# Kernel optimization log

Hardware: AMD Instinct MI355X
Metric: run time of the kernel (lower is better)

The kernel has to match this reference:

```python
import math
import jax, jax.numpy as jnp
from jax import lax
import numpy as np

D_MODEL = 1024
BATCH = 2
SEQ = 8192
DEPTH = 1
DEC_BATCH = 128
DEC_SEQ = 4
PAST_LEN = 2048
PAGE_SIZE = 128

H_M = 4
DH_M = 128
W_M = H_M * DH_M
CHUNK = 64
F_BIAS_LO = 3.0
F_BIAS_HI = 6.0
H_D = 4
DQK_D = 64
DV_D = 2 * DQK_D
W_D = H_D * DV_D
Q_BLOCK = 128
D_FF = 2816
CONV_W = 3
EPS = 1e-6
IN_SIZES = (W_M, W_M, W_M, W_M, 2 * H_M, H_D * 2 * DQK_D, H_D * 2 * DQK_D, W_D, D_MODEL, D_MODEL)
D_IN = 4 * W_M + 2 * H_M + 2 * H_D * 2 * DQK_D + W_D + 2 * D_MODEL


def rms_norm(x, g):
    xf = x.astype(jnp.float32)
    y = xf * lax.rsqrt(jnp.mean(xf * xf, axis=-1, keepdims=True) + EPS)
    return (y * g.astype(jnp.float32)).astype(x.dtype)


def adaln_terms(c, w_ada, b_ada):
    ada = jnp.einsum('bd,de->be', c, w_ada) + b_ada
    return jnp.split(ada[:, None, :], 6, axis=-1)


def split_columns(z):
    offsets = np.cumsum(np.array(IN_SIZES))[:-1].tolist()
    return jnp.split(z, offsets, axis=-1)


def chunk_len(t):
    return CHUNK if t % CHUNK == 0 else t


def mlstm_scan(q, k, v, i_raw, logf, C0, n0, m0):
    B, T, H, Dh = q.shape
    L = chunk_len(T)
    nc = T // L

    def to_chunks(a):
        return jnp.moveaxis(a.reshape((B, nc, L) + a.shape[2:]), 1, 0)

    causal = jnp.tril(jnp.ones((L, L), dtype=bool))[None, :, :, None]

    def step(carry, blk):
        C, n, m = carry
        qb, kb, vb, ib, fb = blk
        F = jnp.cumsum(fb, axis=1)
        a = ib - F
        m_t = F + jnp.maximum(m[:, None, :], lax.cummax(a, axis=1))
        logD = jnp.where(causal, F[:, :, None, :] + a[:, None, :, :] - m_t[:, :, None, :], -jnp.inf)
        s = jnp.einsum('bthd,bshd->btsh', qb, kb) * jnp.exp(logD)
        inter = jnp.exp(F + m[:, None, :] - m_t)
        num = jnp.einsum('btsh,bshv->bthv', s, vb) + inter[..., None] * jnp.einsum('bhvd,bthd->bthv', C, qb)
        den = jnp.sum(s, axis=2) + inter * jnp.einsum('bhd,bthd->bth', n, qb)
        h = num / jnp.maximum(jnp.abs(den), jnp.exp(-m_t))[..., None]
        m_end = m_t[:, -1]
        F_end = F[:, -1]
        w_end = jnp.exp(F_end[:, None, :] + a - m_end[:, None, :])
        decay = jnp.exp(F_end + m - m_end)
        C_new = decay[..., None, None] * C + jnp.einsum('bsh,bshv,bshd->bhvd', w_end, vb, kb)
        n_new = decay[..., None] * n + jnp.einsum('bsh,bshd->bhd', w_end, kb)
        return (C_new, n_new, m_end), h

    blocks = (to_chunks(q), to_chunks(k), to_chunks(v), to_chunks(i_raw), to_chunks(logf))
    (C, n, m), hs = lax.scan(step, (C0, n0, m0), blocks)
    return jnp.moveaxis(hs, 0, 1).reshape(B, T, H, Dh), C, n, m


def mlstm_branch(mq, mk, mv, mo, mif, b_if, g_norm, C0, n0, m0):
    B, T, _ = mq.shape
    f32 = jnp.float32
    q = mq.astype(f32).reshape(B, T, H_M, DH_M)
    k = mk.astype(f32).reshape(B, T, H_M, DH_M) * (DH_M ** -0.5)
    v = mv.astype(f32).reshape(B, T, H_M, DH_M)
    gates = mif.astype(f32) + b_if.astype(f32)
    i_raw = gates[..., :H_M]
    logf = jax.nn.log_sigmoid(gates[..., H_M:])
    h, C, n, m = mlstm_scan(q, k, v, i_raw, logf, C0.astype(f32), n0.astype(f32), m0.astype(f32))
    h = rms_norm(h, g_norm.reshape(H_M, DH_M)).astype(mq.dtype)
    out = jax.nn.sigmoid(mo) * h.reshape(B, T, W_M)
    return out, C, n, m


def diff_attend(q1, q2, k1, k2, v, mask, lam):
    scale = DQK_D ** -0.5
    s1 = jnp.einsum('bqhd,bkhd->bhqk', q1, k1).astype(jnp.float32) * scale
    s2 = jnp.einsum('bqhd,bkhd->bhqk', q2, k2).astype(jnp.float32) * scale
    s1 = jnp.where(mask, s1, -jnp.inf)
    s2 = jnp.where(mask, s2, -jnp.inf)
    a = jax.nn.softmax(s1, axis=-1) - lam * jax.nn.softmax(s2, axis=-1)
    return jnp.einsum('bhqk,bkhv->bqhv', a.astype(v.dtype), v)


def diff_branch(dq, dk, dv, lq1, lk1, lq2, lk2, g_norm, lam_init, past_k, past_v):
    B, T, _ = dq.shape
    f32 = jnp.float32
    q = dq.reshape(B, T, H_D, 2 * DQK_D)
    k_rows = dk.reshape(B, T, H_D, 2 * DQK_D)
    v_rows = dv.reshape(B, T, H_D, DV_D)
    lam = (jnp.exp(jnp.sum(lq1.astype(f32) * lk1.astype(f32)))
           - jnp.exp(jnp.sum(lq2.astype(f32) * lk2.astype(f32))) + lam_init)
    q1, q2 = q[..., :DQK_D], q[..., DQK_D:]
    if past_k is None:
        k1, k2 = k_rows[..., :DQK_D], k_rows[..., DQK_D:]
        nb = T // Q_BLOCK
        key_pos = jnp.arange(T)

        def block(args):
            bi, qb1, qb2 = args
            q_pos = bi * Q_BLOCK + jnp.arange(Q_BLOCK)
            return diff_attend(qb1, qb2, k1, k2, v_rows, key_pos[None, :] <= q_pos[:, None], lam)

        def to_blocks(a):
            return jnp.moveaxis(a.reshape(B, nb, Q_BLOCK, H_D, DQK_D), 1, 0)

        o = lax.map(block, (jnp.arange(nb), to_blocks(q1), to_blocks(q2)))
        o = jnp.moveaxis(o, 0, 1).reshape(B, T, H_D, DV_D)
    else:
        past_len = past_k.shape[1]
        k_all = jnp.concatenate([past_k.astype(k_rows.dtype), k_rows], axis=1)
        v_all = jnp.concatenate([past_v.astype(v_rows.dtype), v_rows], axis=1)
        mask = jnp.arange(past_len + T)[None, :] <= past_len + jnp.arange(T)[:, None]
        o = diff_attend(q1, q2, k_all[..., :DQK_D], k_all[..., DQK_D:], v_all, mask, lam)
    o = rms_norm(o, g_norm.reshape(H_D, DV_D)) * (1.0 - lam_init)
    return o.reshape(B, T, W_D), k_rows, v_rows


def conv_ffn(h, w_up, conv_w, conv_b, w_down, conv_state):
    T = h.shape[1]
    u = jnp.einsum('btd,df->btf', h, w_up)
    a, b = u[..., :D_FF], u[..., D_FF:]
    a_ext = jnp.concatenate([conv_state.astype(a.dtype), a], axis=1)
    conv = conv_b
    for j in range(CONV_W):
        conv = conv + conv_w[j] * a_ext[:, j:j + T]
    out = jnp.einsum('btf,fd->btd', jax.nn.gelu(conv, approximate=True) * b, w_down)
    return out, a_ext[:, -(CONV_W - 1):]


def layer_forward(x, c, p, lam_init, past_k, past_v, C0, n0, m0, conv0):
    shift1, scale1, gate1, shift2, scale2, gate2 = adaln_terms(c, p['w_ada'], p['b_ada'])
    h = rms_norm(x, p['g_pre_mix']) * (1.0 + scale1) + shift1
    z = jnp.einsum('btd,de->bte', h, p['w_in'])
    mq, mk, mv, mo, mif, dq, dk, dv, gm, gd = split_columns(z)
    hm, C, n, m = mlstm_branch(mq, mk, mv, mo, mif, p['b_if'], p['g_mlstm'], C0, n0, m0)
    hd, k_rows, v_rows = diff_branch(dq, dk, dv, p['lq1'], p['lk1'], p['lq2'], p['lk2'],
                                     p['g_diff'], lam_init, past_k, past_v)
    merged = (jax.nn.sigmoid(gm) * jnp.einsum('btw,wd->btd', hm, p['w_proj_m'])
              + jax.nn.sigmoid(gd) * jnp.einsum('btw,wd->btd', hd, p['w_proj_d']))
    y = jnp.einsum('btd,de->bte', merged, p['w_out'])
    x = x + gate1 * rms_norm(y, p['g_post_mix'])
    h2 = rms_norm(x, p['g_pre_ffn']) * (1.0 + scale2) + shift2
    f, conv_new = conv_ffn(h2, p['w_up'], p['conv_w'], p['conv_b'], p['w_down'], conv0)
    x = x + gate2 * rms_norm(f, p['g_post_ffn'])
    return x, k_rows, v_rows, C, n, m, conv_new


def setup_inputs(seed: int = 0) -> dict:
    key = jax.random.key(seed)
    ks = jax.random.split(key, 40)
    n_pages = PAST_LEN // PAGE_SIZE
    n_used = DEC_BATCH * n_pages
    n_pool = (n_used * 5) // 4

    def nrm(k, shape, scale=1.0):
        return scale * jax.random.normal(k, shape, jnp.float32)

    def gain(k, shape):
        return 1.0 + 0.05 * jax.random.normal(k, shape, jnp.float32)

    page_table = jax.random.permutation(ks[6], n_pool)[:n_used].reshape(DEC_BATCH, n_pages).astype(jnp.int32)
    f_bias = jnp.broadcast_to(jnp.linspace(F_BIAS_LO, F_BIAS_HI, H_M, dtype=jnp.float32), (DEPTH, H_M))
    b_if = jnp.concatenate([nrm(ks[16], (DEPTH, H_M), 0.1), f_bias + nrm(ks[17], (DEPTH, H_M), 0.1)], axis=-1)
    return {
        'x_prompt': nrm(ks[0], (BATCH, SEQ, D_MODEL)),
        'x_sample': nrm(ks[1], (DEC_BATCH, DEC_SEQ, D_MODEL)),
        'c_prompt': nrm(ks[2], (BATCH, D_MODEL)),
        'c_sample': nrm(ks[3], (DEC_BATCH, D_MODEL)),
        'cache_k': nrm(ks[4], (DEPTH, n_pool, PAGE_SIZE, H_D, 2 * DQK_D)),
        'cache_v': nrm(ks[5], (DEPTH, n_pool, PAGE_SIZE, H_D, DV_D)),
        'page_table': page_table,
        'state_C': nrm(ks[7], (DEPTH, DEC_BATCH, H_M, DH_M, DH_M), 0.1),
        'state_n': nrm(ks[8], (DEPTH, DEC_BATCH, H_M, DH_M), 0.1),
        'state_m': jax.random.uniform(ks[9], (DEPTH, DEC_BATCH, H_M), jnp.float32, 0.0, 4.0),
        'state_conv': nrm(ks[10], (DEPTH, DEC_BATCH, CONV_W - 1, D_FF)),
        'w_ada': nrm(ks[11], (DEPTH, D_MODEL, 6 * D_MODEL), 0.5 * D_MODEL ** -0.5),
        'b_ada': nrm(ks[12], (DEPTH, 6 * D_MODEL), 0.01),
        'g_pre_mix': gain(ks[13], (DEPTH, D_MODEL)),
        'g_post_mix': gain(ks[14], (DEPTH, D_MODEL)),
        'w_in': nrm(ks[15], (DEPTH, D_MODEL, D_IN), D_MODEL ** -0.5),
        'b_if': b_if,
        'g_mlstm': gain(ks[18], (DEPTH, W_M)),
        'lambda_q1': nrm(ks[19], (DEPTH, DQK_D), 0.1),
        'lambda_k1': nrm(ks[20], (DEPTH, DQK_D), 0.1),
        'lambda_q2': nrm(ks[21], (DEPTH, DQK_D), 0.1),
        'lambda_k2': nrm(ks[22], (DEPTH, DQK_D), 0.1),
        'g_diff': gain(ks[23], (DEPTH, W_D)),
        'w_proj_m': nrm(ks[24], (DEPTH, W_M, D_MODEL), W_M ** -0.5),
        'w_proj_d': nrm(ks[25], (DEPTH, W_D, D_MODEL), W_D ** -0.5),
        'w_out': nrm(ks[26], (DEPTH, D_MODEL, D_MODEL), D_MODEL ** -0.5),
        'g_pre_ffn': gain(ks[27], (DEPTH, D_MODEL)),
        'g_post_ffn': gain(ks[28], (DEPTH, D_MODEL)),
        'w_up': nrm(ks[29], (DEPTH, D_MODEL, 2 * D_FF), D_MODEL ** -0.5),
        'conv_w': nrm(ks[30], (DEPTH, CONV_W, D_FF), CONV_W ** -0.5),
        'conv_b': nrm(ks[31], (DEPTH, D_FF), 0.01),
        'w_down': nrm(ks[32], (DEPTH, D_FF, D_MODEL), D_FF ** -0.5),
    }


def reference(x_prompt, x_sample, c_prompt, c_sample, cache_k, cache_v, page_table,
              state_C, state_n, state_m, state_conv, w_ada, b_ada, g_pre_mix, g_post_mix,
              w_in, b_if, g_mlstm, lambda_q1, lambda_k1, lambda_q2, lambda_k2, g_diff,
              w_proj_m, w_proj_d, w_out, g_pre_ffn, g_post_ffn, w_up, conv_w, conv_b, w_down):
    f32 = jnp.float32
    B = x_prompt.shape[0]
    n_seq, n_pages = page_table.shape
    page = cache_k.shape[2]
    xp, xs = x_prompt, x_sample
# ... rest of the reference not shown
```

## Files before the change

### kernel.hip

```cpp
#include <hip/hip_runtime.h>
#include <cstdio>
#include <cstdint>

#define LAS __attribute__((address_space(3)))
#define GAS __attribute__((address_space(1)))
typedef unsigned short bf16_t;
typedef short bf16x8 __attribute__((ext_vector_type(8)));
typedef short s16x4 __attribute__((ext_vector_type(4)));
typedef short v4i16_t __attribute__((ext_vector_type(4)));
typedef float f32x2 __attribute__((ext_vector_type(2)));
typedef float f32x4 __attribute__((ext_vector_type(4)));
typedef float f32x16 __attribute__((ext_vector_type(16)));
typedef unsigned u32x2 __attribute__((ext_vector_type(2)));
typedef unsigned u32x4 __attribute__((ext_vector_type(4)));
typedef __bf16 bf16x2_t __attribute__((ext_vector_type(2)));
typedef GAS unsigned gu32;

constexpr int DM = 1024, TP = 8192, MP = 16384, MS = 512, MT = MP + MS;
constexpr int NSEQ = 128, TS = 4, NPAGES = 16, PAGE = 128, PAST = 2048;
constexpr int DIN = 5640, ZP = 5632, DFF = 2816;
constexpr int ZQ = 0, ZK = 512, ZV = 1024, ZO = 1536, ZDQ = 2048, ZDK = 2560, ZDV = 3072, ZGM = 3584, ZGD = 4608;
constexpr float EPS = 1e-6f, LAM_INIT = 0.2f, LOG2E = 1.4426950408889634f;
constexpr float QSCALE = 0.125f * LOG2E;
constexpr float KSCALE = 0.08838834764831845f;
// ... 327 lines not shown
#pragma unroll
            for (int ks = 0; ks < 8; ++ks) { f32x4 a = *(const f32x4*)(cr + 128 * w + 16 * ks + 8 * h), b = *(const f32x4*)(cr + 128 * w + 16 * ks + 8 * h + 4);
                if (R >= 130) { a = (f32x4){0.f, 0.f, 0.f, 0.f}; b = a; }
                acc = MFMA32(pack8(a, b), bw[ks], acc); }
#pragma unroll
            for (int i = 0; i < 16; ++i) part[(w * 32 + crow(i, h)) * 32 + r] = acc[i];
            WG_BAR();
#pragma unroll
            for (int k = 0; k < 2; ++k) { const int idx = F.tid + 512 * k, row = idx >> 5, col = idx & 31; float s = 0.f;
#pragma unroll
                for (int ww = 0; ww < 8; ++ww) s += part[(ww * 32 + row) * 32 + col];
                const int Rr = 32 * rt + row; if (Rr < 130) FP_ADA[(size_t)Rr * 6144 + n0 + col] = s + FP_b_ada[n0 + col]; }
            WG_BAR();
        }
    }
}
__device__ __forceinline__ int crow_of(int m) { return m < MP ? (m >> 13) : 2 + ((m - MP) >> 2); }
__device__ __forceinline__ const float* xrow_of(const Frame& F, int m) { return m < MP ? FP_x_prompt + (size_t)m * DM : FP_x_sample + (size_t)(m - MP) * DM; }
__device__ __forceinline__ void p1_norm_gates(const Frame& F) {
    LAS float* wg = (LAS float*)F.lds;
    for (int i = F.tid; i < 8192; i += NTHR) { const int k = i >> 3, g = i & 7; wg[g * 1024 + k] = FP_w_in[(size_t)k * DIN + 2048 + g]; }
    WG_BAR();
    const int lane = F.lane, gw = F.vcu * NWAVES + F.wave, NGW = F.G * NWAVES;
    f32x4 gp[4];
#pragma unroll
    for (int j = 0; j < 4; ++j) gp[j] = *(const f32x4*)(FP_g_pre_mix + 4 * lane + 256 * j);
    for (int m = gw; m < MT; m += NGW) {
        const float* xr = xrow_of(F, m); const float* ada = FP_ADA + (size_t)crow_of(m) * 6144;
        f32x4 v[4]; float ss = 0.f;
#pragma unroll
        for (int j = 0; j < 4; ++j) { v[j] = *(const f32x4*)(xr + 4 * lane + 256 * j); ss += (v[j].x * v[j].x + v[j].y * v[j].y) + (v[j].z * v[j].z + v[j].w * v[j].w); }
        const float rs = rsqrtf(wave_sum(ss) * (1.f / DM) + EPS);
        float gd[8];
#pragma unroll
        for (int g = 0; g < 8; ++g) gd[g] = 0.f;
#pragma unroll
        for (int j = 0; j < 4; ++j) { const f32x4 sh = *(const f32x4*)(ada + 4 * lane + 256 * j), sc = *(const f32x4*)(ada + 1024 + 4 * lane + 256 * j);
            f32x4 hv = (v[j] * rs * gp[j]) * (sc + 1.f) + sh; v[j] = hv;
#pragma unroll
            for (int g = 0; g < 8; ++g) { const f32x4 wv = *(const LAS f32x4*)(wg + g * 1024 + 4 * lane + 256 * j); gd[g] += (hv.x * wv.x + hv.y * wv.y) + (hv.z * wv.z + hv.w * wv.w); }
            u32x2 o; o.x = pk2(hv.x, hv.y); o.y = pk2(hv.z, hv.w); *(u32x2*)(FP_H1 + (size_t)m * DM + 4 * lane + 256 * j) = o; }
#pragma unroll
        for (int g = 0; g < 8; ++g) gd[g] = wave_sum(gd[g]);
        if (lane == 0) { const f32x4 bi = *(const f32x4*)FP_b_if, bf = *(const f32x4*)(FP_b_if + 4);
            *(f32x4*)(FP_IG + (size_t)m * 4) = (f32x4){gd[0] + bi.x, gd[1] + bi.y, gd[2] + bi.z, gd[3] + bi.w};
            *(f32x4*)(FP_LF + (size_t)m * 4) = (f32x4){log_sigmoid(gd[4] + bf.x), log_sigmoid(gd[5] + bf.y), log_sigmoid(gd[6] + bf.z), log_sigmoid(gd[7] + bf.w)}; }
    }
}
struct EpiZ {
    bf16_t* Z; float* out;
    __device__ __forceinline__ void st8(int row, int col, f32x4 v0, f32x4 v1) const {
        const int pn = col >> 8; const float sc = (pn == 2 || pn == 3) ? KSCALE : ((pn == 8 || pn == 9) ? QSCALE : 1.f);
        if (pn >= 10 && pn < 14) { const int kv = pn >= 12; const int c = col - (kv ? ZDV : ZDK);
            float* o = row < MP ? out + (kv ? OFF_VP : OFF_KP) + (size_t)row * 512 + c : out + (kv ? OFF_VS : OFF_KS) + (size_t)(row - MP) * 512 + c;
            *(f32x4*)o = v0; *(f32x4*)(o + 4) = v1; }
        *(bf16x8*)(Z + (size_t)row * ZP + col) = pack8(v0 * sc, v1 * sc);
    }
};
struct EpiPM {
    const bf16_t* Z; bf16_t* MG;
    __device__ __forceinline__ void st4(int row, int col, f32x4 v) const {
// ... 128 lines not shown
      for (int t = 0; t < 4; ++t) { ps[t] += __shfl_xor(ps[t], 1); ps[t] += __shfl_xor(ps[t], 2); if (dq == 0) numI[t * 128 + vrow] = ps[t]; } }
    WG_BAR();
    { const int t = tid >> 7, v = tid & 127;
      const float it = gl[12 + t], mtt = gl[16 + t];
      float num = it * numI[tid], den = it * nq[t];
#pragma unroll
      for (int s = 0; s < 4; ++s) { const float sv = Sm[t * 4 + s]; num += sv * vs[s * 128 + v]; den += sv; }
      const float hval = num / fmaxf(fabsf(den), __expf(-mtt));
      const float ssw = wave_sum(hval * hval); if (lane == 0) red[wid] = ssw;
      WG_BAR();
      const float rms = rsqrtf((red[2 * t] + red[2 * t + 1]) * (1.f / 128.f) + EPS);
      const float mo = bf2f(FP_Z[(size_t)(mrow + t) * ZP + ZO + h * 128 + v]);
      FP_HM[(size_t)(mrow + t) * 512 + h * 128 + v] = f2bf(hval * rms * FP_g_mlstm[h * 128 + v] * sigmoidf_(mo));
      if (tid < 128) { const float n0v = FP_state_n[(size_t)u * 128 + tid]; float nn = decay * n0v;
          nn += wend0 * ks[tid] + wend1 * ks[128 + tid] + wend2 * ks[256 + tid] + wend3 * ks[384 + tid];
          FP_out[OFF_NS + (size_t)u * 128 + tid] = nn; }
      if (tid == 0) FP_out[OFF_MS + u] = m_end; }
    WG_BAR();
}
__device__ __forceinline__ void mlstm_scan_item(const Frame& F, int item) {
    const int bh = item >> 5, j = item & 31, e = 512 * j + F.tid; const bool nthr = (j == 0 && F.tid < 128);
    float C = 0.f, m = 0.f, nacc = 0.f;
    const float* Ub = FP_U + (size_t)bh * 128 * 16384 + e; bf16_t* Cp = FP_CPREV + (size_t)bh * 128 * 16384 + e;
    for (int c0 = 0; c0 < 128; c0 += 8) {
        float uu[8], un[8];
#pragma unroll
        for (int i = 0; i < 8; ++i) { uu[i] = Ub[(size_t)(c0 + i) * 16384]; un[i] = nthr ? FP_NU[(size_t)(bh * 128 + c0 + i) * 128 + F.tid] : 0.f; }
#pragma unroll
        for (int i = 0; i < 8; ++i) { const int c = c0 + i; const float fs = FP_ST[2 * (bh * 128 + c)], ml = FP_ST[2 * (bh * 128 + c) + 1];
            Cp[(size_t)c * 16384] = f2bf(C);
            if (nthr) FP_NPREV[(size_t)(bh * 128 + c) * 128 + F.tid] = nacc;
            if (j == 0 && F.tid == 0) FP_MPREV[bh * 128 + c] = m;
            const float mn = fs + fmaxf(m, ml), dec = __expf(fs + m - mn), sc = __expf(fs + ml - mn);
            C = dec * C + sc * uu[i]; nacc = dec * nacc + sc * un[i]; m = mn; }
    }
    FP_out[OFF_CP + (size_t)bh * 16384 + e] = C;
    if (nthr) FP_out[OFF_NP + bh * 128 + F.tid] = nacc;
    if (j == 0 && F.tid == 0) FP_out[OFF_MP + bh] = m;
}
__device__ __forceinline__ void mlstm_C_unit(const Frame& F, int u) {
    const int bh = u >> 7, c = u & 127, b = bh >> 2, h = bh & 3, m0 = b * TP + c * 64;
    const int tid = F.tid, lane = F.lane, wid = F.wave, r32 = lane & 31, hi = lane >> 5;
    LAS unsigned char* Vt = F.lds; LAS float* Fa = (LAS float*)(F.lds + 20480); LAS float* aa = Fa + 64; LAS float* Aa = aa + 64; LAS float* dqp = Aa + 64;   LAS float* ssq = dqp + 512;
    if (wid == 0) {
        const float lf = FP_LF[(size_t)(m0 + lane) * 4 + h], ig = FP_IG[(size_t)(m0 + lane) * 4 + h];
        const float Fc = wave_scan_sum(lf, lane), a = ig - Fc, Ac = wave_scan_max(a, lane);
        Fa[lane] = Fc; aa[lane] = a; Aa[lane] = Ac;
    }
#pragma unroll
    for (int i = 0; i < 2; ++i) { const int idx = tid + 512 * i, row = idx >> 4, ch = idx & 15;
        *(LAS u32x4*)(Vt + row * VROW + ch * 16) = *(const u32x4*)(FP_Z + (size_t)(m0 + row) * ZP + ZV + h * 128 + ch * 8); }
    { const int t = tid & 63, part = tid >> 6; const bf16_t* qp = FP_Z + (size_t)(m0 + t) * ZP + ZQ + h * 128 + 16 * part; const float* np = FP_NPREV + (size_t)u * 128 + 16 * part;
// ... 229 lines not shown
#pragma unroll
            for (int s = 0; s < 4; ++s) { const u32x2 vv = *(const u32x2*)(FP_Z + (size_t)(mrow + s) * ZP + ZDV + h * 128 + 4 * l5);
                const f32x4 vf = {bflo(vv.x), bfhi(vv.x), bflo(vv.y), bfhi(vv.y)};
#pragma unroll
                for (int c = 0; c < 8; ++c) { const float pp = (hh == 0) ? Sbuf[c * SB_P + PAST + s] : 0.f; acc[c] += vf * pp; } }
        }
#pragma unroll
        for (int c = 0; c < 8; ++c) { acc[c].x += __shfl_xor(acc[c].x, 32); acc[c].y += __shfl_xor(acc[c].y, 32); acc[c].z += __shfl_xor(acc[c].z, 32); acc[c].w += __shfl_xor(acc[c].w, 32);
            if (hh == 0) *(LAS f32x4*)(part + (wid * 8 + c) * 128 + 4 * l5) = acc[c]; }
    }
    WG_BAR();
    { const int t = tid >> 7, v = tid & 127; float o1 = 0.f, o2 = 0.f;
#pragma unroll
      for (int w = 0; w < 8; ++w) { o1 += part[(w * 8 + t) * 128 + v]; o2 += part[(w * 8 + 4 + t) * 128 + v]; }
      const float ov = o1 * rlv[t] - lam * o2 * rlv[4 + t];
      const float ssw = wave_sum(ov * ov); if (lane == 0) red[wid] = ssw;
      WG_BAR();
      const float rms = rsqrtf((red[2 * t] + red[2 * t + 1]) * (1.f / 128.f) + EPS) * (1.f - LAM_INIT);
      FP_HD[(size_t)(mrow + t) * 512 + h * 128 + v] = f2bf(ov * rms * FP_g_diff[h * 128 + v]); }
    WG_BAR();
}
__device__ __forceinline__ void rows_post_mix(const Frame& F) {
    const int lane = F.lane, gw = F.vcu * NWAVES + F.wave, NGW = F.G * NWAVES;
    for (int m = gw; m < MT; m += NGW) {
        const float* xr = xrow_of(F, m); const float* ada = FP_ADA + (size_t)crow_of(m) * 6144; const float* yr = FP_Y + (size_t)m * DM;
        f32x4 y[4], x1[4]; float ss = 0.f;
#pragma unroll
        for (int j = 0; j < 4; ++j) { y[j] = *(const f32x4*)(yr + 4 * lane + 256 * j); ss += (y[j].x * y[j].x + y[j].y * y[j].y) + (y[j].z * y[j].z + y[j].w * y[j].w); }
        const float rs = rsqrtf(wave_sum(ss) * (1.f / DM) + EPS); float s1 = 0.f;
#pragma unroll
        for (int j = 0; j < 4; ++j) { const int c = 4 * lane + 256 * j; const f32x4 xv = *(const f32x4*)(xr + c), gp = *(const f32x4*)(FP_g_post_mix + c), g1 = *(const f32x4*)(ada + 2048 + c);
            x1[j] = xv + g1 * (y[j] * rs * gp); *(f32x4*)(FP_out + OFF_Y + (size_t)m * DM + c) = x1[j];
            s1 += (x1[j].x * x1[j].x + x1[j].y * x1[j].y) + (x1[j].z * x1[j].z + x1[j].w * x1[j].w); }
        const float r1 = rsqrtf(wave_sum(s1) * (1.f / DM) + EPS);
#pragma unroll
        for (int j = 0; j < 4; ++j) { const int c = 4 * lane + 256 * j; const f32x4 gf = *(const f32x4*)(FP_g_pre_ffn + c), sh = *(const f32x4*)(ada + 3072 + c), sc = *(const f32x4*)(ada + 4096 + c);
            const f32x4 hv = (x1[j] * r1 * gf) * (sc + 1.f) + sh; u32x2 o; o.x = pk2(hv.x, hv.y); o.y = pk2(hv.z, hv.w); *(u32x2*)(FP_H1 + (size_t)m * DM + c) = o; }
    }
}
__device__ __forceinline__ void rows_final(const Frame& F) {
    const int lane = F.lane, gw = F.vcu * NWAVES + F.wave, NGW = F.G * NWAVES;
    for (int m = gw; m < MT; m += NGW) {
        const float* ada = FP_ADA + (size_t)crow_of(m) * 6144; const float* yr = FP_Y + (size_t)m * DM; float* orow = FP_out + OFF_Y + (size_t)m * DM;
        f32x4 y[4]; float ss = 0.f;
#pragma unroll
        for (int j = 0; j < 4; ++j) { y[j] = *(const f32x4*)(yr + 4 * lane + 256 * j); ss += (y[j].x * y[j].x + y[j].y * y[j].y) + (y[j].z * y[j].z + y[j].w * y[j].w); }
        const float rs = rsqrtf(wave_sum(ss) * (1.f / DM) + EPS);
#pragma unroll
        for (int j = 0; j < 4; ++j) { const int c = 4 * lane + 256 * j; const f32x4 xv = *(const f32x4*)(orow + c), gp = *(const f32x4*)(FP_g_post_ffn + c), g2 = *(const f32x4*)(ada + 5120 + c);
            *(f32x4*)(orow + c) = xv + g2 * (y[j] * rs * gp); }
    }
}
__device__ __forceinline__ float gelu_tanh(float x) { const float u = 1.5957691216057308f * (x + 0.044715f * x * x * x); return x * __builtin_amdgcn_rcpf(1.f + __builtin_amdgcn_exp2f(-u * LOG2E)); }
__device__ __forceinline__ void geglu_phase(const Frame& F) {
    const size_t NIT = (size_t)MT * 352; const size_t stride = (size_t)F.G * NTHR;
    for (size_t it = (size_t)F.vcu * NTHR + F.tid; it < NIT; it += stride) {
        const int m = (int)(it / 352), ch = (int)(it % 352), f0 = 8 * ch;
        f32x4 a0, a1, p10, p11, p20, p21, b0, b1;
        unpack8(*(const u32x4*)(FP_UA + (size_t)m * DFF + f0), a0, a1); unpack8(*(const u32x4*)(FP_UB + (size_t)m * DFF + f0), b0, b1);
        const f32x4 z4 = {0.f, 0.f, 0.f, 0.f};
        if (m < MP) { const int t = m & (TP - 1);
            if (t >= 1) unpack8(*(const u32x4*)(FP_UA + (size_t)(m - 1) * DFF + f0), p10, p11); else { p10 = z4; p11 = z4; }
            if (t >= 2) unpack8(*(const u32x4*)(FP_UA + (size_t)(m - 2) * DFF + f0), p20, p21); else { p20 = z4; p21 = z4; }
        } else { const int t = (m - MP) & 3, n = (m - MP) >> 2; const float* st = FP_state_conv + (size_t)n * 2 * DFF + f0;
            if (t >= 1) unpack8(*(const u32x4*)(FP_UA + (size_t)(m - 1) * DFF + f0), p10, p11); else { p10 = *(const f32x4*)(st + DFF); p11 = *(const f32x4*)(st + DFF + 4); }
            if (t >= 2) unpack8(*(const u32x4*)(FP_UA + (size_t)(m - 2) * DFF + f0), p20, p21);
            else if (t == 1) { p20 = *(const f32x4*)(st + DFF); p21 = *(const f32x4*)(st + DFF + 4); } else { p20 = *(const f32x4*)st; p21 = *(const f32x4*)(st + 4); } }
        const f32x4 w00 = *(const f32x4*)(FP_conv_w + f0), w01 = *(const f32x4*)(FP_conv_w + f0 + 4), w10 = *(const f32x4*)(FP_conv_w + DFF + f0), w11 = *(const f32x4*)(FP_conv_w + DFF + f0 + 4),
                    w20 = *(const f32x4*)(FP_conv_w + 2 * DFF + f0), w21 = *(const f32x4*)(FP_conv_w + 2 * DFF + f0 + 4), cb0 = *(const f32x4*)(FP_conv_b + f0), cb1 = *(const f32x4*)(FP_conv_b + f0 + 4);
        f32x4 c0 = cb0 + w00 * p20 + w10 * p10 + w20 * a0, c1 = cb1 + w01 * p21 + w11 * p11 + w21 * a1;
        c0.x = gelu_tanh(c0.x) * b0.x; c0.y = gelu_tanh(c0.y) * b0.y; c0.z = gelu_tanh(c0.z) * b0.z; c0.w = gelu_tanh(c0.w) * b0.w;
        c1.x = gelu_tanh(c1.x) * b1.x; c1.y = gelu_tanh(c1.y) * b1.y; c1.z = gelu_tanh(c1.z) * b1.z; c1.w = gelu_tanh(c1.w) * b1.w;
        *(bf16x8*)(FP_GB + (size_t)m * DFF + f0) = pack8(c0, c1);
    }
}

constexpr int NPHASE = 15;
__global__ void __launch_bounds__(NTHR, 2) fwd_kernel(Args args) {
    extern __shared__ __attribute__((aligned(16))) unsigned char lds_raw[];
    Frame F;
    F.lds = (LAS unsigned char*)lds_raw;
    F.tid = threadIdx.x; F.lane = F.tid & 63; F.wave = __builtin_amdgcn_readfirstlane(F.tid >> 6);
    F.G = gridDim.x; { const int bx = blockIdx.x; F.vcu = (F.G % 8 == 0) ? (bx % 8) * (F.G / 8) + bx / 8 : bx; }
    F.a = &args; unsigned char* ws = args.ws;
    volatile LAS unsigned* MISC = (volatile LAS unsigned*)(F.lds + MISC_OFF);
    for (int u = F.tid; u < (LDS_BYTES - RING_BYTES) / 4; u += NTHR) ((LAS unsigned*)(F.lds + RING_BYTES))[u] = 0u;
    __syncthreads();
    const int lo = args.ph_lo, hi = args.ph_hi;
    const bool multi = (hi - lo) > 1;
    XcdBarrier bar; bar.bar = (unsigned*)(ws + WS_CTL) + CW_BAR; bar.x = 0; bar.st = nullptr;
    if (multi) bar = xcd_barrier_post((unsigned*)(ws + WS_CTL) + CW_BAR, MISC + 8);
#define IN(k) (lo <= (k) && (k) < hi)
#define SEAM(k) do { if (IN(k) && IN((k) + 1)) xcd_barrier(bar); } while (0)

    if (IN(0)) { p0_ada(F); p0_transposes(F); } SEAM(0);
    if (IN(1)) { p1_norm_gates(F); } SEAM(1);
    if (IN(2)) { pg8::Gemm g{FP_H1, FP_WinT, MT, ZP, DM}; pg8::StaticOrder S; S.init(MT, ZP, F.G, (int)blockIdx.x); EpiZ E{FP_Z, FP_out}; pg8::gemm_phase(F.lds, g, S, E); } SEAM(2);
    if (IN(3)) { for (int i = 0; i < 4; ++i) { const int u = F.vcu * 4 + i; if (u < 1024) mlstm_A_unit(F, u); }
                 if (F.G != 256) for (int u = 4 * F.G + F.vcu; u < 1024; u += F.G) mlstm_A_unit(F, u);
                 for (int u = F.vcu; u < 512; u += F.G) smlstm_unit(F, u); } SEAM(3);
    if (IN(4)) { for (int it = F.vcu; it < 256; it += F.G) mlstm_scan_item(F, it); } SEAM(4);
    if (IN(5)) { for (int i = F.vcu; i < 256; i += F.G) { const int bh = i >> 5, s = i & 31; attn_half_unit(F, bh, s, 0, FP_O1); attn_half_unit(F, bh, 31 - s, 1, FP_O2); }
                 const float lam = lambda_full(F, F.lane);
                 for (int u = F.vcu; u < 512; u += F.G) decode_unit(F, u, lam); } SEAM(5);
    if (IN(6)) { for (int i = 0; i < 4; ++i) { const int u = F.vcu * 4 + i; if (u < 1024) mlstm_C_unit(F, u); }
                 if (F.G != 256) for (int u = 4 * F.G + F.vcu; u < 1024; u += F.G) mlstm_C_unit(F, u);
                 attn_combine_rows(F); } SEAM(6);
    if (IN(7)) { pg8::Gemm g{FP_HM, FP_WpmT, MP, DM, 512}; pg8::StaticOrder S; S.init(MP, DM, F.G, (int)blockIdx.x); EpiPM E{FP_Z, FP_MG}; pg8::gemm_phase(F.lds, g, S, E);
                 skinny_gemm(F, FP_HM + (size_t)MP * 512, FP_WpmT, 512, E); } SEAM(7);
    if (IN(8)) { pg8::Gemm g{FP_HD, FP_WpdT, MP, DM, 512}; pg8::StaticOrder S; S.init(MP, DM, F.G, (int)blockIdx.x); EpiPD E{FP_Z, FP_MG}; pg8::gemm_phase(F.lds, g, S, E);
                 skinny_gemm(F, FP_HD + (size_t)MP * 512, FP_WpdT, 512, E); } SEAM(8);
    if (IN(9)) { pg8::Gemm g{FP_MG, FP_WoutT, MP, DM, DM}; pg8::StaticOrder S; S.init(MP, DM, F.G, (int)blockIdx.x); EpiF32 E{FP_Y}; pg8::gemm_phase(F.lds, g, S, E);
                 skinny_gemm(F, FP_MG + (size_t)MP * DM, FP_WoutT, DM, E); } SEAM(9);
    if (IN(10)) { rows_post_mix(F); } SEAM(10);
    if (IN(11)) { pg8::Gemm g{FP_H1, FP_WupT, MT, 2 * DFF, DM}; pg8::StaticOrder S; S.init(MT, 2 * DFF, F.G, (int)blockIdx.x); EpiUp E{FP_UA, FP_UB, FP_out}; pg8::gemm_phase(F.lds, g, S, E); } SEAM(11);
    if (IN(12)) { geglu_phase(F); } SEAM(12);
    if (IN(13)) { pg8::Gemm g{FP_GB, FP_WdownT, MP, DM, DFF}; pg8::StaticOrder S; S.init(MP, DM, F.G, (int)blockIdx.x); EpiF32 E{FP_Y}; pg8::gemm_phase(F.lds, g, S, E);
                  skinny_gemm(F, FP_GB + (size_t)MP * DFF, FP_WdownT, DFF, E); } SEAM(13);
    if (IN(14)) { rows_final(F); }
#undef IN
#undef SEAM
}

#ifndef MK_ONE_LAUNCH
#define MK_ONE_LAUNCH 1
#endif
extern "C" void kernel_launch(void* const* d_in, const int* in_sizes, int n_in, void* d_out, int out_size, void* d_ws, size_t ws_size, hipStream_t stream) {
    static int grid = 0;
    if (grid == 0) {
        if (n_in != 32 || out_size != (int)OUT_TOTAL || ws_size < WS_END) { fprintf(stderr, "kernel_launch: unexpected sizes n_in %d out %d ws %zu\n", n_in, out_size, ws_size); grid = -1; return; }
        int dev = 0, cus = 0, per_cu = 0;
        if (hipGetDevice(&dev) != hipSuccess || hipDeviceGetAttribute(&cus, hipDeviceAttributeMultiprocessorCount, dev) != hipSuccess) { grid = -1; return; }
        if (hipFuncSetAttribute((const void*)fwd_kernel, hipFuncAttributeMaxDynamicSharedMemorySize, LDS_BYTES) != hipSuccess) { fprintf(stderr, "kernel_launch: hipFuncSetAttribute failed\n"); grid = -1; return; }
        if (hipOccupancyMaxActiveBlocksPerMultiprocessor(&per_cu, (const void*)fwd_kernel, NTHR, LDS_BYTES) != hipSuccess || per_cu < 1) fprintf(stderr, "kernel_launch: occupancy query reports %d\n", per_cu);
        (void)hipGetLastError();
        grid = cus;
    }
    if (grid < 0) return;
    if (hipMemsetAsync((char*)d_ws + WS_CTL, 0, CTL_ZERO_BYTES, stream) != hipSuccess) return;
    Args a{};
    for (int i = 0; i < 32; ++i) a.in[i] = d_in[i];
    a.out = (float*)d_out; a.ws = (unsigned char*)d_ws;
// ... 8 lines not shown
```

Measured before the change: 1.591 ms.

## Prefetch rows and cache adaLN vectors in row phases; block GeGLU conv over rows

The row-wise norm phases (pre-mix gates, post-mix, final) now give each wave a contiguous range of rows, prefetch the next row's inputs and reload the adaLN shift/scale/gate vectors only when the conditioning row changes. Loop-invariant gamma and scale products are folded once. The GeGLU conv phase is restructured so each thread owns an 8-channel column across a 66-row block, keeping the conv history in registers instead of re-reading the two previous UA rows for every element. The mLSTM scan loads 32 chunk values per batch instead of 8. A DUPMASK debug macro (off by default) is added to re-run phases for timing, and phase 1 gets an extra workgroup barrier. The trade-offs are more register pressure, and the GeGLU phase now uses only 352 threads per block.

```diff
diff --git a/kernel.hip b/kernel.hip
--- a/kernel.hip
+++ b/kernel.hip
@@ -373,21 +373,33 @@
     for (int i = F.tid; i < 8192; i += NTHR) { const int k = i >> 3, g = i & 7; wg[g * 1024 + k] = FP_w_in[(size_t)k * DIN + 2048 + g]; }
     WG_BAR();
     const int lane = F.lane, gw = F.vcu * NWAVES + F.wave, NGW = F.G * NWAVES;
-    f32x4 gp[4];
-#pragma unroll
-    for (int j = 0; j < 4; ++j) gp[j] = *(const f32x4*)(FP_g_pre_mix + 4 * lane + 256 * j);
-    for (int m = gw; m < MT; m += NGW) {
-        const float* xr = xrow_of(F, m); const float* ada = FP_ADA + (size_t)crow_of(m) * 6144;
+    const int r_lo = (int)(((long)gw * MT) / NGW), r_hi = (int)(((long)(gw + 1) * MT) / NGW);
+    f32x4 gp[4], gs[4], sh[4], vn[4];
+#pragma unroll
+    for (int j = 0; j < 4; ++j) { gp[j] = *(const f32x4*)(FP_g_pre_mix + 4 * lane + 256 * j); gs[j] = gp[j]; sh[j] = gp[j]; vn[j] = gp[j]; }
+    int ccur = -1;
+    if (r_lo < r_hi) { const float* xr = xrow_of(F, r_lo);
+#pragma unroll
+        for (int j = 0; j < 4; ++j) vn[j] = *(const f32x4*)(xr + 4 * lane + 256 * j); }
+    for (int m = r_lo; m < r_hi; ++m) {
         f32x4 v[4]; float ss = 0.f;
 #pragma unroll
-        for (int j = 0; j < 4; ++j) { v[j] = *(const f32x4*)(xr + 4 * lane + 256 * j); ss += (v[j].x * v[j].x + v[j].y * v[j].y) + (v[j].z * v[j].z + v[j].w * v[j].w); }
+        for (int j = 0; j < 4; ++j) v[j] = vn[j];
+        if (m + 1 < r_hi) { const float* xr = xrow_of(F, m + 1);
+#pragma unroll
+            for (int j = 0; j < 4; ++j) vn[j] = *(const f32x4*)(xr + 4 * lane + 256 * j); }
+        const int cr = crow_of(m);
+        if (cr != ccur) { ccur = cr; const float* ada = FP_ADA + (size_t)cr * 6144;
+#pragma unroll
+            for (int j = 0; j < 4; ++j) { sh[j] = *(const f32x4*)(ada + 4 * lane + 256 * j); gs[j] = gp[j] * (*(const f32x4*)(ada + 1024 + 4 * lane + 256 * j) + 1.f); } }
+#pragma unroll
+        for (int j = 0; j < 4; ++j) ss += (v[j].x * v[j].x + v[j].y * v[j].y) + (v[j].z * v[j].z + v[j].w * v[j].w);
         const float rs = rsqrtf(wave_sum(ss) * (1.f / DM) + EPS);
         float gd[8];
 #pragma unroll
         for (int g = 0; g < 8; ++g) gd[g] = 0.f;
 #pragma unroll
-        for (int j = 0; j < 4; ++j) { const f32x4 sh = *(const f32x4*)(ada + 4 * lane + 256 * j), sc = *(const f32x4*)(ada + 1024 + 4 * lane + 256 * j);
-            f32x4 hv = (v[j] * rs * gp[j]) * (sc + 1.f) + sh; v[j] = hv;
+        for (int j = 0; j < 4; ++j) { const f32x4 hv = (v[j] * rs) * gs[j] + sh[j];
 #pragma unroll
             for (int g = 0; g < 8; ++g) { const f32x4 wv = *(const LAS f32x4*)(wg + g * 1024 + 4 * lane + 256 * j); gd[g] += (hv.x * wv.x + hv.y * wv.y) + (hv.z * wv.z + hv.w * wv.w); }
             u32x2 o; o.x = pk2(hv.x, hv.y); o.y = pk2(hv.z, hv.w); *(u32x2*)(FP_H1 + (size_t)m * DM + 4 * lane + 256 * j) = o; }
@@ -562,12 +574,12 @@
     const int bh = item >> 5, j = item & 31, e = 512 * j + F.tid; const bool nthr = (j == 0 && F.tid < 128);
     float C = 0.f, m = 0.f, nacc = 0.f;
     const float* Ub = FP_U + (size_t)bh * 128 * 16384 + e; bf16_t* Cp = FP_CPREV + (size_t)bh * 128 * 16384 + e;
-    for (int c0 = 0; c0 < 128; c0 += 8) {
-        float uu[8], un[8];
-#pragma unroll
-        for (int i = 0; i < 8; ++i) { uu[i] = Ub[(size_t)(c0 + i) * 16384]; un[i] = nthr ? FP_NU[(size_t)(bh * 128 + c0 + i) * 128 + F.tid] : 0.f; }
-#pragma unroll
-        for (int i = 0; i < 8; ++i) { const int c = c0 + i; const float fs = FP_ST[2 * (bh * 128 + c)], ml = FP_ST[2 * (bh * 128 + c) + 1];
+    for (int c0 = 0; c0 < 128; c0 += 32) {
+        float uu[32], un[32];
+#pragma unroll
+        for (int i = 0; i < 32; ++i) { uu[i] = Ub[(size_t)(c0 + i) * 16384]; un[i] = nthr ? FP_NU[(size_t)(bh * 128 + c0 + i) * 128 + F.tid] : 0.f; }
+#pragma unroll
+        for (int i = 0; i < 32; ++i) { const int c = c0 + i; const float fs = FP_ST[2 * (bh * 128 + c)], ml = FP_ST[2 * (bh * 128 + c) + 1];
             Cp[(size_t)c * 16384] = f2bf(C);
             if (nthr) FP_NPREV[(size_t)(bh * 128 + c) * 128 + F.tid] = nacc;
             if (j == 0 && F.tid == 0) FP_MPREV[bh * 128 + c] = m;
@@ -843,60 +855,115 @@
 }
 __device__ __forceinline__ void rows_post_mix(const Frame& F) {
     const int lane = F.lane, gw = F.vcu * NWAVES + F.wave, NGW = F.G * NWAVES;
-    for (int m = gw; m < MT; m += NGW) {
-        const float* xr = xrow_of(F, m); const float* ada = FP_ADA + (size_t)crow_of(m) * 6144; const float* yr = FP_Y + (size_t)m * DM;
+    const int r_lo = (int)(((long)gw * MT) / NGW), r_hi = (int)(((long)(gw + 1) * MT) / NGW);
+    f32x4 gpm[4], gpf[4], g1[4], sh2[4], sc2[4], yn[4], xn[4];
+#pragma unroll
+    for (int j = 0; j < 4; ++j) { gpm[j] = *(const f32x4*)(FP_g_post_mix + 4 * lane + 256 * j); gpf[j] = *(const f32x4*)(FP_g_pre_ffn + 4 * lane + 256 * j); g1[j] = gpm[j]; sh2[j] = gpm[j]; sc2[j] = gpm[j]; yn[j] = gpm[j]; xn[j] = gpm[j]; }
+    int ccur = -1;
+    if (r_lo < r_hi) { const float* xr = xrow_of(F, r_lo); const float* yr = FP_Y + (size_t)r_lo * DM;
+#pragma unroll
+        for (int j = 0; j < 4; ++j) { yn[j] = *(const f32x4*)(yr + 4 * lane + 256 * j); xn[j] = *(const f32x4*)(xr + 4 * lane + 256 * j); } }
+    for (int m = r_lo; m < r_hi; ++m) {
         f32x4 y[4], x1[4]; float ss = 0.f;
 #pragma unroll
-        for (int j = 0; j < 4; ++j) { y[j] = *(const f32x4*)(yr + 4 * lane + 256 * j); ss += (y[j].x * y[j].x + y[j].y * y[j].y) + (y[j].z * y[j].z + y[j].w * y[j].w); }
+        for (int j = 0; j < 4; ++j) { y[j] = yn[j]; x1[j] = xn[j]; }
+        if (m + 1 < r_hi) { const float* xr = xrow_of(F, m + 1); const float* yr = FP_Y + (size_t)(m + 1) * DM;
+#pragma unroll
+            for (int j = 0; j < 4; ++j) { yn[j] = *(const f32x4*)(yr + 4 * lane + 256 * j); xn[j] = *(const f32x4*)(xr + 4 * lane + 256 * j); } }
+        const int cr = crow_of(m);
+        if (cr != ccur) { ccur = cr; const float* ada = FP_ADA + (size_t)cr * 6144;
+#pragma unroll
+            for (int j = 0; j < 4; ++j) { const int c = 4 * lane + 256 * j; g1[j] = *(const f32x4*)(ada + 2048 + c) * gpm[j]; sh2[j] = *(const f32x4*)(ada + 3072 + c); sc2[j] = (*(const f32x4*)(ada + 4096 + c) + 1.f) * gpf[j]; } }
+#pragma unroll
+        for (int j = 0; j < 4; ++j) ss += (y[j].x * y[j].x + y[j].y * y[j].y) + (y[j].z * y[j].z + y[j].w * y[j].w);
         const float rs = rsqrtf(wave_sum(ss) * (1.f / DM) + EPS); float s1 = 0.f;
 #pragma unroll
-        for (int j = 0; j < 4; ++j) { const int c = 4 * lane + 256 * j; const f32x4 xv = *(const f32x4*)(xr + c), gp = *(const f32x4*)(FP_g_post_mix + c), g1 = *(const f32x4*)(ada + 2048 + c);
-            x1[j] = xv + g1 * (y[j] * rs * gp); *(f32x4*)(FP_out + OFF_Y + (size_t)m * DM + c) = x1[j];
+        for (int j = 0; j < 4; ++j) { const int c = 4 * lane + 256 * j;
+            x1[j] = x1[j] + g1[j] * (y[j] * rs); *(f32x4*)(FP_out + OFF_Y + (size_t)m * DM + c) = x1[j];
             s1 += (x1[j].x * x1[j].x + x1[j].y * x1[j].y) + (x1[j].z * x1[j].z + x1[j].w * x1[j].w); }
         const float r1 = rsqrtf(wave_sum(s1) * (1.f / DM) + EPS);
 #pragma unroll
-        for (int j = 0; j < 4; ++j) { const int c = 4 * lane + 256 * j; const f32x4 gf = *(const f32x4*)(FP_g_pre_ffn + c), sh = *(const f32x4*)(ada + 3072 + c), sc = *(const f32x4*)(ada + 4096 + c);
-            const f32x4 hv = (x1[j] * r1 * gf) * (sc + 1.f) + sh; u32x2 o; o.x = pk2(hv.x, hv.y); o.y = pk2(hv.z, hv.w); *(u32x2*)(FP_H1 + (size_t)m * DM + c) = o; }
+        for (int j = 0; j < 4; ++j) { const int c = 4 * lane + 256 * j;
+            const f32x4 hv = (x1[j] * r1) * sc2[j] + sh2[j]; u32x2 o; o.x = pk2(hv.x, hv.y); o.y = pk2(hv.z, hv.w); *(u32x2*)(FP_H1 + (size_t)m * DM + c) = o; }
     }
 }
 __device__ __forceinline__ void rows_final(const Frame& F) {
     const int lane = F.lane, gw = F.vcu * NWAVES + F.wave, NGW = F.G * NWAVES;
-    for (int m = gw; m < MT; m += NGW) {
-        const float* ada = FP_ADA + (size_t)crow_of(m) * 6144; const float* yr = FP_Y + (size_t)m * DM; float* orow = FP_out + OFF_Y + (size_t)m * DM;
-        f32x4 y[4]; float ss = 0.f;
-#pragma unroll
-        for (int j = 0; j < 4; ++j) { y[j] = *(const f32x4*)(yr + 4 * lane + 256 * j); ss += (y[j].x * y[j].x + y[j].y * y[j].y) + (y[j].z * y[j].z + y[j].w * y[j].w); }
+    const int r_lo = (int)(((long)gw * MT) / NGW), r_hi = (int)(((long)(gw + 1) * MT) / NGW);
+    f32x4 gpf[4], g2[4], yn[4], xn[4];
+#pragma unroll
+    for (int j = 0; j < 4; ++j) { gpf[j] = *(const f32x4*)(FP_g_post_ffn + 4 * lane + 256 * j); g2[j] = gpf[j]; yn[j] = gpf[j]; xn[j] = gpf[j]; }
+    int ccur = -1;
+    if (r_lo < r_hi) { const float* xr = FP_out + OFF_Y + (size_t)r_lo * DM; const float* yr = FP_Y + (size_t)r_lo * DM;
+#pragma unroll
+        for (int j = 0; j < 4; ++j) { yn[j] = *(const f32x4*)(yr + 4 * lane + 256 * j); xn[j] = *(const f32x4*)(xr + 4 * lane + 256 * j); } }
+    for (int m = r_lo; m < r_hi; ++m) {
+        f32x4 y[4], x1[4]; float ss = 0.f;
+#pragma unroll
+        for (int j = 0; j < 4; ++j) { y[j] = yn[j]; x1[j] = xn[j]; }
+        if (m + 1 < r_hi) { const float* xr = FP_out + OFF_Y + (size_t)(m + 1) * DM; const float* yr = FP_Y + (size_t)(m + 1) * DM;
+#pragma unroll
+            for (int j = 0; j < 4; ++j) { yn[j] = *(const f32x4*)(yr + 4 * lane + 256 * j); xn[j] = *(const f32x4*)(xr + 4 * lane + 256 * j); } }
+        const int cr = crow_of(m);
+        if (cr != ccur) { ccur = cr; const float* ada = FP_ADA + (size_t)cr * 6144;
+#pragma unroll
+            for (int j = 0; j < 4; ++j) g2[j] = *(const f32x4*)(ada + 5120 + 4 * lane + 256 * j) * gpf[j]; }
+#pragma unroll
+        for (int j = 0; j < 4; ++j) ss += (y[j].x * y[j].x + y[j].y * y[j].y) + (y[j].z * y[j].z + y[j].w * y[j].w);
         const float rs = rsqrtf(wave_sum(ss) * (1.f / DM) + EPS);
 #pragma unroll
-        for (int j = 0; j < 4; ++j) { const int c = 4 * lane + 256 * j; const f32x4 xv = *(const f32x4*)(orow + c), gp = *(const f32x4*)(FP_g_post_ffn + c), g2 = *(const f32x4*)(ada + 5120 + c);
-            *(f32x4*)(orow + c) = xv + g2 * (y[j] * rs * gp); }
+        for (int j = 0; j < 4; ++j) *(f32x4*)(FP_out + OFF_Y + (size_t)m * DM + 4 * lane + 256 * j) = x1[j] + g2[j] * (y[j] * rs);
     }
 }
 __device__ __forceinline__ float gelu_tanh(float x) { const float u = 1.5957691216057308f * (x + 0.044715f * x * x * x); return x * __builtin_amdgcn_rcpf(1.f + __builtin_amdgcn_exp2f(-u * LOG2E)); }
+__device__ __forceinline__ void geglu_hist(const Frame& F, int m, int f0, f32x4& p10, f32x4& p11, f32x4& p20, f32x4& p21) {
+    const f32x4 z4 = {0.f, 0.f, 0.f, 0.f};
+    if (m < MP) { const int t = m & (TP - 1);
+        if (t >= 1) unpack8(*(const u32x4*)(FP_UA + (size_t)(m - 1) * DFF + f0), p10, p11); else { p10 = z4; p11 = z4; }
+        if (t >= 2) unpack8(*(const u32x4*)(FP_UA + (size_t)(m - 2) * DFF + f0), p20, p21); else { p20 = z4; p21 = z4; }
+    } else { const int t = (m - MP) & 3, n = (m - MP) >> 2; const float* st = FP_state_conv + (size_t)n * 2 * DFF + f0;
+        if (t >= 1) unpack8(*(const u32x4*)(FP_UA + (size_t)(m - 1) * DFF + f0), p10, p11); else { p10 = *(const f32x4*)(st + DFF); p11 = *(const f32x4*)(st + DFF + 4); }
+        if (t >= 2) unpack8(*(const u32x4*)(FP_UA + (size_t)(m - 2) * DFF + f0), p20, p21);
+        else if (t == 1) { p20 = *(const f32x4*)(st + DFF); p21 = *(const f32x4*)(st + DFF + 4); } else { p20 = *(const f32x4*)st; p21 = *(const f32x4*)(st + 4); } }
+}
 __device__ __forceinline__ void geglu_phase(const Frame& F) {
-    const size_t NIT = (size_t)MT * 352; const size_t stride = (size_t)F.G * NTHR;
-    for (size_t it = (size_t)F.vcu * NTHR + F.tid; it < NIT; it += stride) {
-        const int m = (int)(it / 352), ch = (int)(it % 352), f0 = 8 * ch;
-        f32x4 a0, a1, p10, p11, p20, p21, b0, b1;
-        unpack8(*(const u32x4*)(FP_UA + (size_t)m * DFF + f0), a0, a1); unpack8(*(const u32x4*)(FP_UB + (size_t)m * DFF + f0), b0, b1);
-        const f32x4 z4 = {0.f, 0.f, 0.f, 0.f};
-        if (m < MP) { const int t = m & (TP - 1);
-            if (t >= 1) unpack8(*(const u32x4*)(FP_UA + (size_t)(m - 1) * DFF + f0), p10, p11); else { p10 = z4; p11 = z4; }
-            if (t >= 2) unpack8(*(const u32x4*)(FP_UA + (size_t)(m - 2) * DFF + f0), p20, p21); else { p20 = z4; p21 = z4; }
-        } else { const int t = (m - MP) & 3, n = (m - MP) >> 2; const float* st = FP_state_conv + (size_t)n * 2 * DFF + f0;
-            if (t >= 1) unpack8(*(const u32x4*)(FP_UA + (size_t)(m - 1) * DFF + f0), p10, p11); else { p10 = *(const f32x4*)(st + DFF); p11 = *(const f32x4*)(st + DFF + 4); }
-            if (t >= 2) unpack8(*(const u32x4*)(FP_UA + (size_t)(m - 2) * DFF + f0), p20, p21);
-            else if (t == 1) { p20 = *(const f32x4*)(st + DFF); p21 = *(const f32x4*)(st + DFF + 4); } else { p20 = *(const f32x4*)st; p21 = *(const f32x4*)(st + 4); } }
-        const f32x4 w00 = *(const f32x4*)(FP_conv_w + f0), w01 = *(const f32x4*)(FP_conv_w + f0 + 4), w10 = *(const f32x4*)(FP_conv_w + DFF + f0), w11 = *(const f32x4*)(FP_conv_w + DFF + f0 + 4),
-                    w20 = *(const f32x4*)(FP_conv_w + 2 * DFF + f0), w21 = *(const f32x4*)(FP_conv_w + 2 * DFF + f0 + 4), cb0 = *(const f32x4*)(FP_conv_b + f0), cb1 = *(const f32x4*)(FP_conv_b + f0 + 4);
-        f32x4 c0 = cb0 + w00 * p20 + w10 * p10 + w20 * a0, c1 = cb1 + w01 * p21 + w11 * p11 + w21 * a1;
-        c0.x = gelu_tanh(c0.x) * b0.x; c0.y = gelu_tanh(c0.y) * b0.y; c0.z = gelu_tanh(c0.z) * b0.z; c0.w = gelu_tanh(c0.w) * b0.w;
-        c1.x = gelu_tanh(c1.x) * b1.x; c1.y = gelu_tanh(c1.y) * b1.y; c1.z = gelu_tanh(c1.z) * b1.z; c1.w = gelu_tanh(c1.w) * b1.w;
-        *(bf16x8*)(FP_GB + (size_t)m * DFF + f0) = pack8(c0, c1);
+    constexpr int RB = 66, NBLK = MT / RB;
+    if (F.tid >= 352) return;
+    const int f0 = 8 * F.tid;
+    const f32x4 w00 = *(const f32x4*)(FP_conv_w + f0), w01 = *(const f32x4*)(FP_conv_w + f0 + 4), w10 = *(const f32x4*)(FP_conv_w + DFF + f0), w11 = *(const f32x4*)(FP_conv_w + DFF + f0 + 4),
+                w20 = *(const f32x4*)(FP_conv_w + 2 * DFF + f0), w21 = *(const f32x4*)(FP_conv_w + 2 * DFF + f0 + 4), cb0 = *(const f32x4*)(FP_conv_b + f0), cb1 = *(const f32x4*)(FP_conv_b + f0 + 4);
+    for (int blk = F.vcu; blk < NBLK; blk += F.G) {
+        const int m0 = blk * RB;
+        f32x4 p10, p11, p20, p21;
+        geglu_hist(F, m0, f0, p10, p11, p20, p21);
+        u32x4 qa[4], qb[4];
+#pragma unroll
+        for (int i = 0; i < 4; ++i) { qa[i] = *(const u32x4*)(FP_UA + (size_t)(m0 + i) * DFF + f0); qb[i] = *(const u32x4*)(FP_UB + (size_t)(m0 + i) * DFF + f0); }
+        for (int r0 = 0; r0 < RB; r0 += 4) {
+#pragma unroll
+            for (int i = 0; i < 4; ++i) {
+                const int r = r0 + i;
+                if (r < RB) {
+                    const int m = m0 + r;
+                    f32x4 a0, a1, b0, b1; unpack8(qa[i], a0, a1); unpack8(qb[i], b0, b1);
+                    if (r + 4 < RB) { qa[i] = *(const u32x4*)(FP_UA + (size_t)(m + 4) * DFF + f0); qb[i] = *(const u32x4*)(FP_UB + (size_t)(m + 4) * DFF + f0); }
+                    const bool seq_start = (m < MP) ? ((m & (TP - 1)) == 0) : (((m - MP) & 3) == 0);
+                    if (seq_start && r != 0) geglu_hist(F, m, f0, p10, p11, p20, p21);
+                    f32x4 c0 = cb0 + w00 * p20 + w10 * p10 + w20 * a0, c1 = cb1 + w01 * p21 + w11 * p11 + w21 * a1;
+                    c0.x = gelu_tanh(c0.x) * b0.x; c0.y = gelu_tanh(c0.y) * b0.y; c0.z = gelu_tanh(c0.z) * b0.z; c0.w = gelu_tanh(c0.w) * b0.w;
+                    c1.x = gelu_tanh(c1.x) * b1.x; c1.y = gelu_tanh(c1.y) * b1.y; c1.z = gelu_tanh(c1.z) * b1.z; c1.w = gelu_tanh(c1.w) * b1.w;
+                    *(bf16x8*)(FP_GB + (size_t)m * DFF + f0) = pack8(c0, c1);
+                    p20 = p10; p21 = p11; p10 = a0; p11 = a1;
+                }
+            }
+        }
     }
 }
 
 constexpr int NPHASE = 15;
+#ifndef DUPMASK
+#define DUPMASK 0
+#endif
 __global__ void __launch_bounds__(NTHR, 2) fwd_kernel(Args args) {
     extern __shared__ __attribute__((aligned(16))) unsigned char lds_raw[];
     Frame F;
@@ -914,31 +981,33 @@
 #define IN(k) (lo <= (k) && (k) < hi)
 #define SEAM(k) do { if (IN(k) && IN((k) + 1)) xcd_barrier(bar); } while (0)
 
-    if (IN(0)) { p0_ada(F); p0_transposes(F); } SEAM(0);
-    if (IN(1)) { p1_norm_gates(F); } SEAM(1);
-    if (IN(2)) { pg8::Gemm g{FP_H1, FP_WinT, MT, ZP, DM}; pg8::StaticOrder S; S.init(MT, ZP, F.G, (int)blockIdx.x); EpiZ E{FP_Z, FP_out}; pg8::gemm_phase(F.lds, g, S, E); } SEAM(2);
-    if (IN(3)) { for (int i = 0; i < 4; ++i) { const int u = F.vcu * 4 + i; if (u < 1024) mlstm_A_unit(F, u); }
+#define DUP(k, ...) do { { __VA_ARGS__ } if ((DUPMASK >> (k)) & 1) { __VA_ARGS__ } } while (0)
+    if (IN(0)) { DUP(0,  p0_ada(F); p0_transposes(F); ); } SEAM(0);
+    if (IN(1)) { DUP(1,  p1_norm_gates(F); WG_BAR(); ); } SEAM(1);
+    if (IN(2)) { DUP(2,  pg8::Gemm g{FP_H1, FP_WinT, MT, ZP, DM}; pg8::StaticOrder S; S.init(MT, ZP, F.G, (int)blockIdx.x); EpiZ E{FP_Z, FP_out}; pg8::gemm_phase(F.lds, g, S, E); ); } SEAM(2);
+    if (IN(3)) { DUP(3,  for (int i = 0; i < 4; ++i) { const int u = F.vcu * 4 + i; if (u < 1024) mlstm_A_unit(F, u); }
                  if (F.G != 256) for (int u = 4 * F.G + F.vcu; u < 1024; u += F.G) mlstm_A_unit(F, u);
-                 for (int u = F.vcu; u < 512; u += F.G) smlstm_unit(F, u); } SEAM(3);
-    if (IN(4)) { for (int it = F.vcu; it < 256; it += F.G) mlstm_scan_item(F, it); } SEAM(4);
-    if (IN(5)) { for (int i = F.vcu; i < 256; i += F.G) { const int bh = i >> 5, s = i & 31; attn_half_unit(F, bh, s, 0, FP_O1); attn_half_unit(F, bh, 31 - s, 1, FP_O2); }
+                 for (int u = F.vcu; u < 512; u += F.G) smlstm_unit(F, u); ); } SEAM(3);
+    if (IN(4)) { DUP(4,  for (int it = F.vcu; it < 256; it += F.G) mlstm_scan_item(F, it); ); } SEAM(4);
+    if (IN(5)) { DUP(5,  for (int i = F.vcu; i < 256; i += F.G) { const int bh = i >> 5, s = i & 31; attn_half_unit(F, bh, s, 0, FP_O1); attn_half_unit(F, bh, 31 - s, 1, FP_O2); } );
                  const float lam = lambda_full(F, F.lane);
-                 for (int u = F.vcu; u < 512; u += F.G) decode_unit(F, u, lam); } SEAM(5);
-    if (IN(6)) { for (int i = 0; i < 4; ++i) { const int u = F.vcu * 4 + i; if (u < 1024) mlstm_C_unit(F, u); }
+                 DUP(15,  for (int u = F.vcu; u < 512; u += F.G) decode_unit(F, u, lam); ); } SEAM(5);
+    if (IN(6)) { DUP(6,  for (int i = 0; i < 4; ++i) { const int u = F.vcu * 4 + i; if (u < 1024) mlstm_C_unit(F, u); }
                  if (F.G != 256) for (int u = 4 * F.G + F.vcu; u < 1024; u += F.G) mlstm_C_unit(F, u);
-                 attn_combine_rows(F); } SEAM(6);
-    if (IN(7)) { pg8::Gemm g{FP_HM, FP_WpmT, MP, DM, 512}; pg8::StaticOrder S; S.init(MP, DM, F.G, (int)blockIdx.x); EpiPM E{FP_Z, FP_MG}; pg8::gemm_phase(F.lds, g, S, E);
-                 skinny_gemm(F, FP_HM + (size_t)MP * 512, FP_WpmT, 512, E); } SEAM(7);
+                 attn_combine_rows(F); ); } SEAM(6);
+    if (IN(7)) { DUP(7,  pg8::Gemm g{FP_HM, FP_WpmT, MP, DM, 512}; pg8::StaticOrder S; S.init(MP, DM, F.G, (int)blockIdx.x); EpiPM E{FP_Z, FP_MG}; pg8::gemm_phase(F.lds, g, S, E);
+                 skinny_gemm(F, FP_HM + (size_t)MP * 512, FP_WpmT, 512, E); ); } SEAM(7);
     if (IN(8)) { pg8::Gemm g{FP_HD, FP_WpdT, MP, DM, 512}; pg8::StaticOrder S; S.init(MP, DM, F.G, (int)blockIdx.x); EpiPD E{FP_Z, FP_MG}; pg8::gemm_phase(F.lds, g, S, E);
                  skinny_gemm(F, FP_HD + (size_t)MP * 512, FP_WpdT, 512, E); } SEAM(8);
-    if (IN(9)) { pg8::Gemm g{FP_MG, FP_WoutT, MP, DM, DM}; pg8::StaticOrder S; S.init(MP, DM, F.G, (int)blockIdx.x); EpiF32 E{FP_Y}; pg8::gemm_phase(F.lds, g, S, E);
-                 skinny_gemm(F, FP_MG + (size_t)MP * DM, FP_WoutT, DM, E); } SEAM(9);
-    if (IN(10)) { rows_post_mix(F); } SEAM(10);
-    if (IN(11)) { pg8::Gemm g{FP_H1, FP_WupT, MT, 2 * DFF, DM}; pg8::StaticOrder S; S.init(MT, 2 * DFF, F.G, (int)blockIdx.x); EpiUp E{FP_UA, FP_UB, FP_out}; pg8::gemm_phase(F.lds, g, S, E); } SEAM(11);
-    if (IN(12)) { geglu_phase(F); } SEAM(12);
-    if (IN(13)) { pg8::Gemm g{FP_GB, FP_WdownT, MP, DM, DFF}; pg8::StaticOrder S; S.init(MP, DM, F.G, (int)blockIdx.x); EpiF32 E{FP_Y}; pg8::gemm_phase(F.lds, g, S, E);
-                  skinny_gemm(F, FP_GB + (size_t)MP * DFF, FP_WdownT, DFF, E); } SEAM(13);
+    if (IN(9)) { DUP(9,  pg8::Gemm g{FP_MG, FP_WoutT, MP, DM, DM}; pg8::StaticOrder S; S.init(MP, DM, F.G, (int)blockIdx.x); EpiF32 E{FP_Y}; pg8::gemm_phase(F.lds, g, S, E);
+                 skinny_gemm(F, FP_MG + (size_t)MP * DM, FP_WoutT, DM, E); ); } SEAM(9);
+    if (IN(10)) { DUP(10,  rows_post_mix(F); ); } SEAM(10);
+    if (IN(11)) { DUP(11,  pg8::Gemm g{FP_H1, FP_WupT, MT, 2 * DFF, DM}; pg8::StaticOrder S; S.init(MT, 2 * DFF, F.G, (int)blockIdx.x); EpiUp E{FP_UA, FP_UB, FP_out}; pg8::gemm_phase(F.lds, g, S, E); ); } SEAM(11);
+    if (IN(12)) { DUP(12,  geglu_phase(F); ); } SEAM(12);
+    if (IN(13)) { DUP(13,  pg8::Gemm g{FP_GB, FP_WdownT, MP, DM, DFF}; pg8::StaticOrder S; S.init(MP, DM, F.G, (int)blockIdx.x); EpiF32 E{FP_Y}; pg8::gemm_phase(F.lds, g, S, E);
+                  skinny_gemm(F, FP_GB + (size_t)MP * DFF, FP_WdownT, DFF, E); ); } SEAM(13);
     if (IN(14)) { rows_final(F); }
+#undef DUP
 #undef IN
 #undef SEAM
 }
```

Measured after the change: 1.538 ms. -3.3%, faster.
